# Optimization experiments

Measured on AMD Instinct MI355X. Metric: run time of the kernel, lower is better.

The kernel has to match this reference:

```python
"""Hybrid decoder trunk: 4 layers of parallel head-group token mixing + SwiGLU FFN.

Each layer: RMSNorm -> one combined input projection whose columns are split among
four mixers (chunked causal gMLP spatial gating, multi-scale causal pooling,
sliding-window GQA with attention sinks + shared T5 relative bias, stick-breaking
attention) -> per-mixer output RMSNorm -> concat -> one output projection -> residual;
then RMSNorm -> SwiGLU FFN -> residual. Final RMSNorm.

Input  x: (BATCH, SEQ, D_MODEL) float32. Output: (BATCH, SEQ, D_MODEL).
"""
import math
import jax, jax.numpy as jnp
from jax import lax

D_MODEL = 1024
BATCH = 16
SEQ = 2048
DEPTH = 4

HEAD_DIM = 64
N_MIXERS = 4
GROUP_WIDTH = D_MODEL // N_MIXERS
GROUP_HEADS = GROUP_WIDTH // HEAD_DIM
CHUNK = 128
POOL_WINDOWS = (2, 4, 8, 16)
POOL_GROUPS = len(POOL_WINDOWS)
POOL_GROUP_DIM = GROUP_WIDTH // POOL_GROUPS
WINDOW = 128
SWA_Q_HEADS = GROUP_HEADS
SWA_KV_HEADS = 2
SWA_GROUP = SWA_Q_HEADS // SWA_KV_HEADS
SB_HEADS = GROUP_HEADS
SB_BLOCK = 128
N_BUCKETS = 32
MAX_DISTANCE = 128
D_FF = ((8 * D_MODEL // 3 + 255) // 256) * 256
EPS = 1e-6

IN_SIZES = (GROUP_WIDTH, GROUP_WIDTH, GROUP_WIDTH,
            GROUP_WIDTH, SWA_KV_HEADS * HEAD_DIM, SWA_KV_HEADS * HEAD_DIM,
            GROUP_WIDTH, GROUP_WIDTH, GROUP_WIDTH)
D_IN = sum(IN_SIZES)


def _split_points():
    pts, acc = [], 0
    for s in IN_SIZES[:-1]:
        acc += s
        pts.append(acc)
    return pts


def _rmsnorm(x, g):
    xf = x.astype(jnp.float32)
    y = xf * lax.rsqrt(jnp.mean(xf * xf, axis=-1, keepdims=True) + EPS)
    return (y * g.astype(jnp.float32)).astype(x.dtype)


def _layernorm_noaffine(x):
    xf = x.astype(jnp.float32)
    mu = jnp.mean(xf, axis=-1, keepdims=True)
    xc = xf - mu
    y = xc * lax.rsqrt(jnp.mean(xc * xc, axis=-1, keepdims=True) + EPS)
    return y.astype(x.dtype)


def _chunked_sgu(u, v, w_s, b_s):
    """gMLP spatial gating unit inside 128-position chunks, causal.
    u, v: (B,S,GW); w_s: (H,CHUNK,CHUNK); b_s: (H,CHUNK)."""
    B, S, _ = u.shape
    nc = S // CHUNK
    u = jax.nn.gelu(u)
    v = _layernorm_noaffine(jax.nn.gelu(v).reshape(B, nc, CHUNK, GROUP_HEADS, HEAD_DIM))
    causal = jnp.tril(jnp.ones((CHUNK, CHUNK), w_s.dtype))
    w = w_s * causal[None]
    mix = jnp.einsum('hts,bnshd->bnthd', w, v) + b_s.T[None, None, :, :, None]
    return u * mix.reshape(B, S, GROUP_WIDTH)


def _multiscale_pool(p, w_pool, scale):
    """Trailing-window mean (windows 2,4,8,16 per channel group) minus the token,
    per-group linear map, per-channel scale. p: (B,S,GW)."""
    B, S, _ = p.shape
    pg = p.reshape(B, S, POOL_GROUPS, POOL_GROUP_DIM)
    csum = jnp.cumsum(pg.astype(jnp.float32), axis=1)
    csum = jnp.pad(csum, ((0, 0), (1, 0), (0, 0), (0, 0)))
    t = jnp.arange(S)[:, None]
    win = jnp.array(POOL_WINDOWS, jnp.int32)[None, :]
    start = jnp.maximum(t + 1 - win, 0)
    gidx = jnp.arange(POOL_GROUPS)[None, :]
    window_sum = csum[:, 1:] - csum[:, start, gidx]
    count = (t + 1 - start).astype(jnp.float32)
    pooled = window_sum / count[None, :, :, None]
    y = pooled.astype(p.dtype) - pg
    y = jnp.einsum('bsgc,gcd->bsgd', y, w_pool)
    return y.reshape(B, S, GROUP_WIDTH) * scale


def _t5_bucket(dist):
    """Causal T5 bucketing of distance t - s >= 0 into N_BUCKETS log-spaced buckets."""
    max_exact = N_BUCKETS // 2
    df = jnp.maximum(dist, 1).astype(jnp.float32)
    large = max_exact + (jnp.log(df / max_exact) / math.log(MAX_DISTANCE / max_exact)
                         * (N_BUCKETS - max_exact)).astype(jnp.int32)
    large = jnp.minimum(large, N_BUCKETS - 1)
    return jnp.where(dist < max_exact, dist, large)


def _swa_sink_attention(q, k, v, sinks, rel_bias):
    """Sliding-window (128) GQA with per-head sink logits and T5 bias, banded blocks.
    q: (B,S,GW); k,v: (B,S,KV*HD); sinks: (Hq,); rel_bias: (N_BUCKETS,Hq)."""
    B, S, _ = q.shape
    nb = S // WINDOW
    qb = q.reshape(B, nb, WINDOW, SWA_KV_HEADS, SWA_GROUP, HEAD_DIM)
    kb = k.reshape(B, nb, WINDOW, SWA_KV_HEADS, HEAD_DIM)
    vb = v.reshape(B, nb, WINDOW, SWA_KV_HEADS, HEAD_DIM)
    pad = ((0, 0), (1, 0), (0, 0), (0, 0), (0, 0))
    k2 = jnp.concatenate([jnp.pad(kb, pad)[:, :-1], kb], axis=2)
    v2 = jnp.concatenate([jnp.pad(vb, pad)[:, :-1], vb], axis=2)
    logits = jnp.einsum('bnqhgd,bnkhd->bnhgqk', qb, k2,
                        preferred_element_type=jnp.float32) * (HEAD_DIM ** -0.5)
    dist = (jnp.arange(WINDOW)[:, None] + WINDOW) - jnp.arange(2 * WINDOW)[None, :]
    in_window = (dist >= 0) & (dist < WINDOW)
    bias = rel_bias.astype(jnp.float32)[_t5_bucket(jnp.clip(dist, 0, WINDOW - 1))]
    bias = bias.transpose(2, 0, 1).reshape(SWA_KV_HEADS, SWA_GROUP, WINDOW, 2 * WINDOW)
    not_pad = (jnp.arange(nb)[:, None] > 0) | (jnp.arange(2 * WINDOW)[None, :] >= WINDOW)
    mask = in_window[None] & not_pad[:, None, :]
    logits = jnp.where(mask[None, :, None, None], logits + bias, -1e30)
    sink = jnp.broadcast_to(sinks.astype(jnp.float32).reshape(SWA_KV_HEADS, SWA_GROUP, 1, 1),
                            logits.shape[:-1] + (1,))
    probs = jax.nn.softmax(jnp.concatenate([logits, sink], axis=-1), axis=-1)[..., :-1]
    out = jnp.einsum('bnhgqk,bnkhd->bnqhgd', probs.astype(v.dtype), v2)
    return out.reshape(B, S, GROUP_WIDTH)


def _stick_breaking_attention(q, k, v):
    """Strictly causal stick-breaking attention, swept in 128-query blocks.
    A[t,s] = sigmoid(z_ts) * prod_{s<j<t} (1 - sigmoid(z_tj)), in log space.
    q,k,v: (B,S,GW)."""
    B, S, _ = q.shape
    nb = S // SB_BLOCK
    kh = k.reshape(B, S, SB_HEADS, HEAD_DIM)
    vh = v.reshape(B, S, SB_HEADS, HEAD_DIM)
    qb = q.reshape(B, nb, SB_BLOCK, SB_HEADS, HEAD_DIM).transpose(1, 0, 2, 3, 4)
    key_pos = jnp.arange(S)
    scale = HEAD_DIM ** -0.5

    def block(args):
        qblk, n = args
        z = jnp.einsum('bqhd,bkhd->bhqk', qblk, kh,
                       preferred_element_type=jnp.float32) * scale
        q_pos = n * SB_BLOCK + jnp.arange(SB_BLOCK)
        causal = key_pos[None, :] < q_pos[:, None]
        log_1m = jnp.where(causal, jax.nn.log_sigmoid(-z), 0.0)
        tail = lax.cumsum(log_1m, axis=3, reverse=True) - log_1m
        w = jnp.where(causal, jnp.exp(jax.nn.log_sigmoid(z) + tail), 0.0)
        return jnp.einsum('bhqk,bkhd->bqhd', w.astype(v.dtype), vh)

    out = lax.map(block, (qb, jnp.arange(nb)))
    return out.transpose(1, 0, 2, 3, 4).reshape(B, S, GROUP_WIDTH)


def setup_inputs(seed: int = 0) -> dict:
    key = jax.random.key(seed)
    ks = jax.random.split(key, 16)
    f32 = jnp.float32
    nrm = lambda k, shape, s: jax.random.normal(k, shape, f32) * s
    return {
        "x": jax.random.normal(ks[0], (BATCH, SEQ, D_MODEL), f32),
        "w_in": nrm(ks[1], (DEPTH, D_MODEL, D_IN), D_MODEL ** -0.5),
        "w_out": nrm(ks[2], (DEPTH, D_MODEL, D_MODEL), D_MODEL ** -0.5),
        "sgu_w": nrm(ks[3], (DEPTH, GROUP_HEADS, CHUNK, CHUNK), CHUNK ** -0.5),
        "sgu_b": 1.0 + nrm(ks[4], (DEPTH, GROUP_HEADS, CHUNK), 0.02),
        "pool_w": nrm(ks[5], (DEPTH, POOL_GROUPS, POOL_GROUP_DIM, POOL_GROUP_DIM), POOL_GROUP_DIM ** -0.5),
        "pool_scale": 1.0 + nrm(ks[6], (DEPTH, GROUP_WIDTH), 0.02),
        "swa_sinks": nrm(ks[7], (DEPTH, SWA_Q_HEADS), 1.0),
        "rel_bias": nrm(ks[8], (N_BUCKETS, SWA_Q_HEADS), 0.5),
        "mix_out_gain": 1.0 + nrm(ks[9], (DEPTH, D_MODEL), 0.02),
        "norm_mix": 1.0 + nrm(ks[10], (DEPTH, D_MODEL), 0.02),
        "norm_ffn": 1.0 + nrm(ks[11], (DEPTH, D_MODEL), 0.02),
        "w_gate_up": nrm(ks[12], (DEPTH, D_MODEL, 2 * D_FF), D_MODEL ** -0.5),
        "w_down": nrm(ks[13], (DEPTH, D_FF, D_MODEL), D_FF ** -0.5),
        "norm_final": 1.0 + nrm(ks[14], (D_MODEL,), 0.02),
    }


def reference(x, w_in, w_out, sgu_w, sgu_b, pool_w, pool_scale, swa_sinks, rel_bias,
              mix_out_gain, norm_mix, norm_ffn, w_gate_up, w_down, norm_final):
    B, S, _ = x.shape
    splits = _split_points()
    for l in range(DEPTH):
        h = _rmsnorm(x, norm_mix[l])
        proj = h @ w_in[l]
        a_u, a_v, b_in, c_q, c_k, c_v, d_q, d_k, d_v = jnp.split(proj, splits, axis=-1)
        y_a = _chunked_sgu(a_u, a_v, sgu_w[l], sgu_b[l])
        y_b = _multiscale_pool(b_in, pool_w[l], pool_scale[l])
        y_c = _swa_sink_attention(c_q, c_k, c_v, swa_sinks[l], rel_bias)
        y_d = _stick_breaking_attention(d_q, d_k, d_v)
        ycat = jnp.stack([y_a, y_b, y_c, y_d], axis=2)
        ycat = _rmsnorm(ycat, mix_out_gain[l].reshape(N_MIXERS, GROUP_WIDTH))
        x = x + ycat.reshape(B, S, D_MODEL) @ w_out[l]
        h = _rmsnorm(x, norm_ffn[l])
        gate, up = jnp.split(h @ w_gate_up[l], 2, axis=-1)
        x = x + (jax.nn.silu(gate) * up) @ w_down[l]
    return _rmsnorm(x, norm_final)
```

## Files before the change

kernel.hip:

```cpp
#include <hip/hip_runtime.h>
#include <hip/hip_cooperative_groups.h>
#include <cstdio>
#include <cstdint>
namespace cg = cooperative_groups;
namespace pg8 {
#define PG8_LAS __attribute__((address_space(3)))
typedef unsigned short bf16_t;
typedef short bf16x8 __attribute__((ext_vector_type(8)));
typedef float f32x4 __attribute__((ext_vector_type(4)));
typedef unsigned u32x4 __attribute__((ext_vector_type(4)));
constexpr int BM = 256, BK = 64, HALF = 128, HTB = HALF * BK * 2  , STAGE_BYTES = 8 * HTB, NXCD = 8, WGM = 8;

__host__ __device__ __forceinline__ int lds_byte(int r, int c) { const int st = (r >> 4) * 2 + (c >> 5), rr = r & 15, cc = c & 31, ob = rr * 64 + cc * 2; return st * 1024 + (ob ^ (((ob >> 9) & 1) << 5)); }
__host__ __device__ __forceinline__ void stage_rc(int b, int& R, int& C) { const int st = b / 1024, sb = b % 1024, swz = sb ^ (((sb >> 9) & 1) << 5); R = (st >> 1) * 16 + swz / 64; C = (st & 1) * 32 + (swz % 64) / 2; }
__host__ __device__ __forceinline__ int perm32(int rho) { const int n = rho >> 4, i = rho & 15; return 8 * (i >> 2) + 4 * n + (i & 3); }

struct Unit { int pm, pn; };
struct Gemm { const bf16_t* A; const bf16_t* Bt; int M, N, K; };

struct StaticOrder {
    int nM, nN, nwg, G, c;
    __host__ __device__ void init(int M, int N, int G_, int c_) { nM = M / BM; nN = N / BM; nwg = nM * nN; G = G_; c = c_; }
    __host__ __device__ bool next(int i, Unit& u) const {
        const long L = (long)i * G + c; if (L >= nwg) return false;
// ... 356 lines not shown
#pragma unroll
        for (int i = 0; i < 9; ++i) { const int id = tid + 512 * i, r = id >> 5, cc = id & 31; if (id < 143 * 32) *(LAS u32x4*)(PL + r * YS + 8 * cc) = t[i]; }
    }
    __syncthreads();
    {
        const int tok = tid >> 2, g = tid & 3; const int win = 2 << g; const int tseq = ch * 128 + tok; const int cnt = (tseq + 1 < win) ? (tseq + 1) : win;
        const float inv = 1.0f / (float)cnt;
#pragma unroll 1
        for (int hf = 0; hf < 2; ++hf) {
            const LAS bf16_t* src = PL + (tok + 15) * YS + g * 64 + hf * 32;
            float p0[32], s[32];
#pragma unroll
            for (int i = 0; i < 4; ++i) { const u32x4 t = *(const LAS u32x4*)(src + 8 * i);
                p0[8 * i + 0] = bflo(t.x); p0[8 * i + 1] = bfhi(t.x); p0[8 * i + 2] = bflo(t.y); p0[8 * i + 3] = bfhi(t.y); p0[8 * i + 4] = bflo(t.z); p0[8 * i + 5] = bfhi(t.z); p0[8 * i + 6] = bflo(t.w); p0[8 * i + 7] = bfhi(t.w); }
#pragma unroll
            for (int i = 0; i < 32; ++i) s[i] = p0[i];
#pragma unroll 1
            for (int j = 1; j < cnt; ++j) { const LAS bf16_t* sj = src - j * YS;
#pragma unroll
                for (int i = 0; i < 4; ++i) { const u32x4 t = *(const LAS u32x4*)(sj + 8 * i);
                    s[8 * i + 0] += bflo(t.x); s[8 * i + 1] += bfhi(t.x); s[8 * i + 2] += bflo(t.y); s[8 * i + 3] += bfhi(t.y); s[8 * i + 4] += bflo(t.z); s[8 * i + 5] += bfhi(t.z); s[8 * i + 6] += bflo(t.w); s[8 * i + 7] += bfhi(t.w); } }
#pragma unroll
            for (int i = 0; i < 4; ++i) { u32x4 o; o.x = pk2(s[8 * i + 0] * inv - p0[8 * i + 0], s[8 * i + 1] * inv - p0[8 * i + 1]); o.y = pk2(s[8 * i + 2] * inv - p0[8 * i + 2], s[8 * i + 3] * inv - p0[8 * i + 3]);
                o.z = pk2(s[8 * i + 4] * inv - p0[8 * i + 4], s[8 * i + 5] * inv - p0[8 * i + 5]); o.w = pk2(s[8 * i + 6] * inv - p0[8 * i + 6], s[8 * i + 7] * inv - p0[8 * i + 7]);
                *(LAS u32x4*)(Y + tok * YS + g * 64 + hf * 32 + 8 * i) = o; }
        }
    }
    __syncthreads();
    const int c = lane & 15, q = lane >> 4, wv = tid >> 6;
    const size_t trow = row0 + 16 * wv + c; float ssq = 0.f;
    const LAS bf16_t* ybase = Y + (16 * wv + c) * YS + 8 * q;
    const bf16_t* pbase = pwt + (size_t)c * 64 + 8 * q;
    f32x4 yv[4][4];
#pragma unroll
    for (int g = 0; g < 4; ++g) {
#pragma unroll
        for (int n = 0; n < 4; ++n) yv[g][n] = (f32x4){0.f, 0.f, 0.f, 0.f};
#pragma unroll
        for (int ks = 0; ks < 2; ++ks) { const bf16x8 bfrag = *(const LAS bf16x8*)(ybase + g * 64 + 32 * ks);
#pragma unroll
            for (int n = 0; n < 4; ++n) { const bf16x8 a = *(const bf16x8*)(pbase + (g * 64 + 16 * n) * 64 + 32 * ks); yv[g][n] = MFMA16(a, bfrag, yv[g][n]); } }
#pragma unroll
        for (int n = 0; n < 4; ++n) { const f32x4 sc = *(const f32x4*)(pscale + g * 64 + 16 * n + 4 * q); yv[g][n] = yv[g][n] * sc; ssq += ssq4(yv[g][n]); }
    }
    ssq += __shfl_xor(ssq, 16); ssq += __shfl_xor(ssq, 32);
    const float rs = rsqrtf(ssq * (1.0f / 256.0f) + EPS);
    bf16_t* yrow = ycat + trow * DM + 256 + 4 * q;
#pragma unroll
    for (int g = 0; g < 4; ++g)
#pragma unroll
        for (int n = 0; n < 4; ++n) st4(yrow + g * 64 + 16 * n, yv[g][n] * rs);
}

__device__ __forceinline__ void mixer_C(LAS unsigned char* L, const bf16_t* proj, const float* sinks, const float* rel_bias, bf16_t* ycat, int b, int qb, int tid, int lane, int w) {
    constexpr int KS = 72, SS = 164;
    const int wv = tid >> 6;
    LAS bf16_t* KL = (LAS bf16_t*)L;
    LAS bf16_t* VL = (LAS bf16_t*)(L + 36864);
    LAS float* S = (LAS float*)(L + 76032) + wv * 16 * SS;
    LAS float* BT = (LAS float*)(L + 160000);
    const size_t row0 = (size_t)b * SEQ + qb * 128;
    const int c = lane & 15, q = lane >> 4;
    const size_t trow = row0 + 16 * wv + c;
    const int skey = tid >> 1, shalf = tid & 1; const bool okk = (qb > 0) || (skey >= 128);
    const bf16_t* ksrc = proj + (row0 - 128 + skey) * DIN + 1024 + shalf * 32;
    u32x4 kr[4], vr[4];
#pragma unroll
    for (int i = 0; i < 4; ++i) { kr[i] = (u32x4){0u, 0u, 0u, 0u}; vr[i] = (u32x4){0u, 0u, 0u, 0u}; if (okk) { kr[i] = *(const u32x4*)(ksrc + 8 * i); vr[i] = *(const u32x4*)(ksrc + 128 + 8 * i); } }
    bf16x8 qf[4][2];
#pragma unroll
    for (int j = 0; j < 4; ++j)
#pragma unroll
        for (int ks = 0; ks < 2; ++ks) qf[j][ks] = *(const bf16x8*)(proj + trow * DIN + 768 + j * 64 + 32 * ks + 8 * q);
    {
        const int j = tid >> 7, dist = tid & 127; int bucket = dist;
        if (dist >= 16) { const int lg = 16 + (int)(__logf((float)dist * (1.0f / 16.0f)) / 2.0794415416798357f * 16.0f); bucket = lg < 31 ? lg : 31; }
        BT[j * 128 + dist] = rel_bias[bucket * 4 + j];
        if (tid < 144) *(LAS u32x4*)(VL + 256 * KS + 8 * tid) = (u32x4){0u, 0u, 0u, 0u};
    }
    const LAS bf16_t* kbase = KL + (16 * wv + c) * KS + 8 * q;
    const LAS bf16_t* vbase = VL + (16 * wv + 8 * q + (c >> 2)) * KS + 4 * (c & 3);
    LAS float* swr = S + c * SS + 4 * q;
    const LAS bf16_t* wrd = (const LAS bf16_t*)(S + c * SS) + 8 * q;
    const int row = lane >> 2, seg = lane & 3;
    LAS float* srd = S + row * SS + 40 * seg;
    f32x4 yv[4][4]; float ssq = 0.f;
#pragma unroll
    for (int kvh = 0; kvh < 2; ++kvh) {
        if (kvh) __syncthreads();
#pragma unroll
        for (int i = 0; i < 4; ++i) { *(LAS u32x4*)(KL + skey * KS + shalf * 32 + 8 * i) = kr[i]; *(LAS u32x4*)(VL + skey * KS + shalf * 32 + 8 * i) = vr[i]; }
        __syncthreads();
        if (kvh == 0 && okk) {
#pragma unroll
            for (int i = 0; i < 4; ++i) { kr[i] = *(const u32x4*)(ksrc + 64 + 8 * i); vr[i] = *(const u32x4*)(ksrc + 64 + 128 + 8 * i); } }
#pragma unroll
        for (int g = 0; g < 2; ++g) { const int j = 2 * kvh + g;
#pragma unroll
            for (int kti = 0; kti < 9; ++kti) { f32x4 s = {0.f, 0.f, 0.f, 0.f};
#pragma unroll
                for (int ks = 0; ks < 2; ++ks) { const bf16x8 a = *(const LAS bf16x8*)(kbase + 16 * kti * KS + 32 * ks); s = MFMA16(a, qf[j][ks], s); }
                *(LAS f32x4*)(swr + 16 * kti) = s; }
            LDSWAIT();
            { const float sink = sinks[j]; const LAS float* bt = BT + j * 128;
                int zz; asm volatile("v_mov_b32 %0, 0" : "=v"(zz));
                const int rowz = row + zz; const int klo = (qb > 0) ? (rowz + 1) : max(rowz + 1, 128 - 16 * w), khi = rowz + 128;
                float lg[40]; float mx = sink;
#pragma unroll
                for (int i4 = 0; i4 < 10; ++i4) { const f32x4 sv = *(const LAS f32x4*)(srd + 4 * i4);
#pragma unroll
                    for (int e = 0; e < 4; ++e) { const int kl = 40 * seg + 4 * i4 + e; const int dist = 128 + rowz - kl; const bool valid = (unsigned)(kl - klo) <= (unsigned)(khi - klo);
                        const int dcl = dist & 127; const float bb = bt[dcl];
                        const float v = valid ? (sv[e] + bb) : -1e30f; lg[4 * i4 + e] = v; mx = fmaxf(mx, v); } }
                mx = fmaxf(mx, __shfl_xor(mx, 1)); mx = fmaxf(mx, __shfl_xor(mx, 2));
                float sum = 0.f;
#pragma unroll
                for (int i = 0; i < 40; ++i) { const float p = (lg[i] > -1e29f) ? fexp(lg[i] - mx) : 0.f; lg[i] = p; sum += p; }
                sum += __shfl_xor(sum, 1); sum += __shfl_xor(sum, 2);
                const float inv = 1.0f / (sum + fexp(sink - mx));
                LDSWAIT();
                LAS bf16_t* Wr = (LAS bf16_t*)(S + row * SS) + 40 * seg;
#pragma unroll
                for (int i8 = 0; i8 < 5; ++i8) { u32x4 o; o.x = pk2(lg[8 * i8 + 0] * inv, lg[8 * i8 + 1] * inv); o.y = pk2(lg[8 * i8 + 2] * inv, lg[8 * i8 + 3] * inv); o.z = pk2(lg[8 * i8 + 4] * inv, lg[8 * i8 + 5] * inv); o.w = pk2(lg[8 * i8 + 6] * inv, lg[8 * i8 + 7] * inv);
                    *(LAS u32x4*)(Wr + 8 * i8) = o; }
            }
            LDSWAIT();
#pragma unroll
            for (int n = 0; n < 4; ++n) yv[j][n] = (f32x4){0.f, 0.f, 0.f, 0.f};
#pragma unroll
            for (int ks = 0; ks < 5; ++ks) { const bf16x8 bfrag = *(const LAS bf16x8*)(wrd + 32 * ks);
#pragma unroll
                for (int n = 0; n < 4; ++n) { const bf16x8 a = tr_frag(vbase + 32 * ks * KS + 16 * n, 4 * KS); yv[j][n] = MFMA16(a, bfrag, yv[j][n]); } }
            LDSWAIT();
#pragma unroll
            for (int n = 0; n < 4; ++n) ssq += ssq4(yv[j][n]);
        }
    }
    ssq += __shfl_xor(ssq, 16); ssq += __shfl_xor(ssq, 32);
    const float rs = rsqrtf(ssq * (1.0f / 256.0f) + EPS);
    bf16_t* yrow = ycat + trow * DM + 512 + 4 * q;
#pragma unroll
    for (int j = 0; j < 4; ++j)
#pragma unroll
        for (int n = 0; n < 4; ++n) st4(yrow + j * 64 + 16 * n, yv[j][n] * rs);
}

__device__ __forceinline__ void mixer_D(LAS unsigned char* L, const bf16_t* proj, bf16_t* ycat, int b, int qb64, int tid, int lane, int w) {
    constexpr int KS = 264, SS = 68, WS = 72;
    const int wv = tid >> 6;
    LAS bf16_t* KL = (LAS bf16_t*)L;
    LAS bf16_t* VL = (LAS bf16_t*)(L + 33792);
    LAS float* S = (LAS float*)(L + 67584) + wv * 16 * SS;
    LAS bf16_t* Wl = (LAS bf16_t*)(L + 102400) + wv * 16 * WS;
    LAS float* RED = (LAS float*)(L + 120832);
    volatile LAS unsigned* FLG = (volatile LAS unsigned*)(L + 121344);
    const int rg = wv & 3, hp = wv >> 2, c = lane & 15, q = lane >> 4;
    const size_t seq0 = (size_t)b * SEQ; const size_t trow = seq0 + qb64 * 64 + 16 * rg + c;
    const int skey = tid >> 3, spart = tid & 7;
    const bf16_t* ksrc0 = proj + (seq0 + skey) * DIN + 1536 + spart * 32;
    LAS bf16_t* kdst = KL + skey * KS + spart * 32;
    LAS bf16_t* vdst = VL + skey * KS + spart * 32;
    u32x4 kr[4], vr[4];
    { const bf16_t* ksrc = ksrc0 + (size_t)qb64 * 64 * DIN;
#pragma unroll
        for (int i = 0; i < 4; ++i) { kr[i] = *(const u32x4*)(ksrc + 8 * i); vr[i] = *(const u32x4*)(ksrc + 256 + 8 * i); } }
    bf16x8 qf[2][2];
#pragma unroll
    for (int hh = 0; hh < 2; ++hh)
#pragma unroll
        for (int ks = 0; ks < 2; ++ks) qf[hh][ks] = *(const bf16x8*)(proj + trow * DIN + 1280 + (2 * hp + hh) * 64 + 32 * ks + 8 * q);
    f32x4 acc[2][4];
#pragma unroll
    for (int hh = 0; hh < 2; ++hh)
#pragma unroll
        for (int n = 0; n < 4; ++n) acc[hh][n] = (f32x4){0.f, 0.f, 0.f, 0.f};
    float carry[2] = {0.f, 0.f};
    const int srow = lane >> 2, seg = lane & 3, qloc = 16 * rg + srow;
    const LAS bf16_t* kbase = KL + c * KS + hp * 128 + 8 * q;
    const LAS bf16_t* vbase = VL + (8 * q + (c >> 2)) * KS + hp * 128 + 4 * (c & 3);
    LAS float* swr = S + c * SS + 4 * q;
    const LAS float* srd = S + srow * SS + 16 * seg;
    LAS bf16_t* wwr = Wl + srow * WS + 16 * seg;
    const LAS bf16_t* wrd = Wl + c * WS + 8 * q;
    if (tid < 2) FLG[tid] = 0u;
    int it = 0;
#pragma unroll 1
    for (int kt = qb64; kt >= 0; --kt, ++it) {
        __syncthreads();
        if (it > 0 && FLG[(it - 1) & 1] == 0u) break;
#pragma unroll
        for (int i = 0; i < 4; ++i) { *(LAS u32x4*)(kdst + 8 * i) = kr[i]; *(LAS u32x4*)(vdst + 8 * i) = vr[i]; }
        __syncthreads();
        if (tid == 0) FLG[(it + 1) & 1] = 0u;
        if (kt > 0) {
            const bf16_t* ksrc = ksrc0 + (size_t)(kt - 1) * 64 * DIN;
#pragma unroll
            for (int i = 0; i < 4; ++i) { kr[i] = *(const u32x4*)(ksrc + 8 * i); vr[i] = *(const u32x4*)(ksrc + 256 + 8 * i); } }
        const bool diag = (kt == qb64);
#pragma unroll
        for (int hh = 0; hh < 2; ++hh) {
#pragma unroll
            for (int kti = 0; kti < 4; ++kti) { f32x4 s = {0.f, 0.f, 0.f, 0.f};
#pragma unroll
                for (int ks = 0; ks < 2; ++ks) { const bf16x8 a = *(const LAS bf16x8*)(kbase + 16 * kti * KS + hh * 64 + 32 * ks); s = MFMA16(a, qf[hh][ks], s); }
                *(LAS f32x4*)(swr + 16 * kti) = s; }
            LDSWAIT();
            {
                float z[16], cs[16];
#pragma unroll
                for (int i4 = 0; i4 < 4; ++i4) { const f32x4 sv = *(const LAS f32x4*)(srd + 4 * i4); z[4 * i4 + 0] = sv[0]; z[4 * i4 + 1] = sv[1]; z[4 * i4 + 2] = sv[2]; z[4 * i4 + 3] = sv[3]; }
                float run = 0.f;
#pragma unroll
                for (int i = 15; i >= 0; --i) { const bool valid = !diag || (16 * seg + i < qloc);
                    const float zz = z[i]; const float e = fexp(-fabsf(zz)); const float sp = fmaxf(zz, 0.f) + __logf(1.0f + e);
                    run += valid ? sp : 0.f; cs[i] = run; }
                const int lb = lane & ~3;
                const float t0 = __shfl(run, lb + 0), t1 = __shfl(run, lb + 1), t2 = __shfl(run, lb + 2), t3 = __shfl(run, lb + 3);
                const float off = carry[hh] + (seg < 1 ? t1 : 0.f) + (seg < 2 ? t2 : 0.f) + (seg < 3 ? t3 : 0.f);
                carry[hh] += (t0 + t1) + (t2 + t3);
                float wvv[16];
#pragma unroll
                for (int i = 0; i < 16; ++i) { const bool valid = !diag || (16 * seg + i < qloc); wvv[i] = valid ? fexp(z[i] - (off + cs[i])) : 0.f; }
                u32x4 o0, o1; o0.x = pk2(wvv[0], wvv[1]); o0.y = pk2(wvv[2], wvv[3]); o0.z = pk2(wvv[4], wvv[5]); o0.w = pk2(wvv[6], wvv[7]); o1.x = pk2(wvv[8], wvv[9]); o1.y = pk2(wvv[10], wvv[11]); o1.z = pk2(wvv[12], wvv[13]); o1.w = pk2(wvv[14], wvv[15]);
                *(LAS u32x4*)(wwr) = o0; *(LAS u32x4*)(wwr + 8) = o1;
            }
            LDSWAIT();
#pragma unroll
            for (int ks = 0; ks < 2; ++ks) { const bf16x8 bfrag = *(const LAS bf16x8*)(wrd + 32 * ks);
#pragma unroll
                for (int n = 0; n < 4; ++n) { const bf16x8 a = tr_frag(vbase + 32 * ks * KS + hh * 64 + 16 * n, 4 * KS); acc[hh][n] = MFMA16(a, bfrag, acc[hh][n]); } }
            LDSWAIT();
        }
        if (__builtin_amdgcn_ballot_w64(fminf(carry[0], carry[1]) < 32.0f) != 0ull) { if (lane == 0) FLG[it & 1] = 1u; }
    }
    float ssq = 0.f;
#pragma unroll
    for (int hh = 0; hh < 2; ++hh)
#pragma unroll
        for (int n = 0; n < 4; ++n) ssq += ssq4(acc[hh][n]);
    ssq += __shfl_xor(ssq, 16); ssq += __shfl_xor(ssq, 32);
    __syncthreads();
    if (q == 0) RED[(16 * rg + c) * 2 + hp] = ssq;
    __syncthreads();
    const float tot = RED[(16 * rg + c) * 2 + 0] + RED[(16 * rg + c) * 2 + 1];
    const float rs = rsqrtf(tot * (1.0f / 256.0f) + EPS);
    bf16_t* yrow = ycat + trow * DM + 768 + hp * 128 + 4 * q;
#pragma unroll
    for (int hh = 0; hh < 2; ++hh)
#pragma unroll
        for (int n = 0; n < 4; ++n) st4(yrow + hh * 64 + 16 * n, acc[hh][n] * rs);
}

#define XB_TMO      128
#define XB_XCNT(j)  (256  + 64 * (j))
#define XB_XSUB(j)  (1280 + 64 * (j))
#define XB_XGEN(j)  (2304 + 64 * (j))
#define XB_TOP      3328
#define XB_TOPGEN   3392
#define XCD_BAR_WORDS 3456
#define XB_SPIN_CAP (1u << 18)

__device__ __forceinline__ unsigned xb_ld(unsigned* p)              { return __hip_atomic_load(p, __ATOMIC_RELAXED, __HIP_MEMORY_SCOPE_AGENT); }
__device__ __forceinline__ unsigned xb_add(unsigned* p, unsigned v) { return __hip_atomic_fetch_add(p, v, __ATOMIC_RELAXED, __HIP_MEMORY_SCOPE_AGENT); }
__device__ __forceinline__ unsigned xb_xcc_id() { return (unsigned)__builtin_amdgcn_s_getreg((3 << 11) | 20) & 0xFu; }
#define XB_SPIN(cond, bar) do { unsigned _sp = 0; while (cond) { __builtin_amdgcn_s_sleep(1); \
    if ((++_sp & 255u) == 0u) { if (xb_ld(&(bar)[XB_TMO])) break; if (_sp > XB_SPIN_CAP) { atomicAdd(&(bar)[XB_TMO], 1u); break; } } } } while (0)

struct XcdBarrier {
    unsigned* bar; unsigned x;
    volatile LAS unsigned* st;
};

__device__ __forceinline__ XcdBarrier xcd_barrier_post(unsigned* bar, volatile LAS unsigned* st) {
    XcdBarrier b; b.bar = bar; b.x = xb_xcc_id(); b.st = st;
    if (threadIdx.x == 0) (void)xb_add(&bar[XB_XCNT(b.x)], 1u);
    return b;
}
__device__ __forceinline__ void xcd_barrier_complete(unsigned* bar, unsigned x, unsigned& nloc, unsigned& nx) {
    const unsigned G = gridDim.x * gridDim.y * gridDim.z;
    unsigned sum, cnt, mine, sp = 0u;
    for (;;) {
        sum = 0u; cnt = 0u; mine = 0u;
#pragma unroll
        for (unsigned j = 0; j < 16; ++j) { const unsigned c = xb_ld(&bar[XB_XCNT(j)]); sum += c; cnt += (c > 0u) ? 1u : 0u; mine = (j == x) ? c : mine; }
        if (sum == G) break;
        __builtin_amdgcn_s_sleep(1);
// ... 54 lines not shown
#define REP_P0 1
#endif
    for (int rep0 = 0; rep0 < REP_P0; ++rep0) {
        LAS float* scr = (LAS float*)(L + wave * 16384);
        const int gw = bx * 8 + wave, NGW = G * 8;
        constexpr int I_IN = (DM / 64) * (DIN / 32), I_OUT = (DM / 64) * (DM / 32), I_GU = (DM / 64) * (2 * DFF / 32), I_DN = (DFF / 64) * (DM / 32), I_L = I_IN + I_OUT + I_GU + I_DN;
        for (int it = gw; it < DEPTH * I_L; it += NGW) {
            const int l = it / I_L; int r = it % I_L;
            if (r < I_IN) { transpose_item(p.w_in + (size_t)l * DM * DIN, DM, DIN, Win_t + (size_t)l * DIN * DM, p.norm_mix + l * DM, 1, scr, r, lane); continue; } r -= I_IN;
            if (r < I_OUT) { transpose_item(p.w_out + (size_t)l * DM * DM, DM, DM, Wout_t + (size_t)l * DM * DM, p.mix_out_gain + l * DM, 0, scr, r, lane); continue; } r -= I_OUT;
            if (r < I_GU) { transpose_item(p.w_gate_up + (size_t)l * DM * 2 * DFF, DM, 2 * DFF, Wgu_t + (size_t)l * 2 * DFF * DM, p.norm_ffn + l * DM, 2, scr, r, lane); continue; } r -= I_GU;
            transpose_item(p.w_down + (size_t)l * DFF * DM, DFF, DM, Wdn_t + (size_t)l * DM * DFF, nullptr, 0, scr, r, lane);
        }
        for (int m = 2 * gw; m < M; m += 2 * NGW) {
            const f32x4* xr = (const f32x4*)(p.x + (size_t)m * DM) + lane; u32x2* o8 = (u32x2*)(XB + (size_t)m * DM) + lane; f32x4 v[2][4];
#pragma unroll
            for (int r = 0; r < 2; ++r)
#pragma unroll
                for (int j = 0; j < 4; ++j) v[r][j] = __builtin_nontemporal_load(xr + r * 256 + 64 * j);
#pragma unroll
            for (int r = 0; r < 2; ++r) { float s = 0.f;
#pragma unroll
                for (int j = 0; j < 4; ++j) { const f32x4 t = v[r][j]; s += ssq4(t); u32x2 o; o.x = pk2(t.x, t.y); o.y = pk2(t.z, t.w); o8[r * 256 + 64 * j] = o; }
                s = wave_sum(s);
                if (lane < 4) SSQ[(size_t)(m + r) * 4 + lane] = (lane == 0) ? s : 0.f; }
        }
        const int gt = bx * NTHR + tid, NGT = G * NTHR;
        for (int e = gt; e < DEPTH * 4 * 128 * 128 / 8; e += NGT) { const int s0 = (e & 15) * 8, t = (e >> 4) & 127; const float* src = p.sgu_w + (size_t)e * 8;
            const f32x4 a = *(const f32x4*)src, bq = *(const f32x4*)(src + 4); float v[8] = {a.x, a.y, a.z, a.w, bq.x, bq.y, bq.z, bq.w};
#pragma unroll
            for (int i = 0; i < 8; ++i) v[i] = (s0 + i <= t) ? v[i] : 0.f;
            u32x4 o; o.x = pk2(v[0], v[1]); o.y = pk2(v[2], v[3]); o.z = pk2(v[4], v[5]); o.w = pk2(v[6], v[7]); *(u32x4*)(SGUW + (size_t)e * 8) = o; }
        for (int e = gt; e < DEPTH * 4 * 64 * 64; e += NGT) { const int cc = e & 63, d = (e >> 6) & 63, lg = e >> 12; PWT[e] = f2bf(p.pool_w[((size_t)lg * 64 + cc) * 64 + d]); }
    }
    grid.sync();
    const XcdBarrier xbar = xcd_barrier_post(barw, xst);

    for (int l = 0; l < DEPTH; ++l) {
#ifndef REP_P1
#define REP_P1 1
#endif
#ifndef NO_P1
        for (int rep = 0; rep < REP_P1; ++rep) { int zk; asm volatile("s_mov_b32 %0, 0" : "=s"(zk)); pg8::Gemm g{XB, Win_t + (size_t)l * DIN * DM, M, DIN, DM + zk}; pg8::StaticOrder S; S.init(M, DIN, G + zk, bx); pg8::EpiIn E{PROJ, SSQ};
          pg8::gemm_phase<pg8::EpiIn, pg8::StaticOrder, true, true>(L, g, S, E, zk); }
#endif
        GSYNC();
#ifndef REP_MIX
#define REP_MIX 1
#endif
#ifndef REP_D
#define REP_D 1
#endif
        for (int rep = 0; rep < REP_MIX; ++rep)
        for (int u = bx; u < 256; u += G) { const int b = u >> 4, ch = u & 15;
            __syncthreads();
#ifndef NO_A
            { int zt; asm volatile("v_mov_b32 %0, 0" : "=v"(zt)); const int t2 = tid + zt; mixer_A(L, PROJ, SGUW + (size_t)l * 4 * 128 * 128, p.sgu_b + l * 4 * 128, YCAT, b, ch, t2, t2 & 63, __builtin_amdgcn_readfirstlane(t2 >> 6)); }
#endif
            __syncthreads();
#ifndef NO_B
            { int zt; asm volatile("v_mov_b32 %0, 0" : "=v"(zt)); const int t2 = tid + zt; mixer_B(L, PROJ, PWT + (size_t)l * 4 * 64 * 64, p.pool_scale + l * 256, YCAT, b, ch, t2, t2 & 63, __builtin_amdgcn_readfirstlane(t2 >> 6)); }
#endif
            __syncthreads();
#ifndef NO_C
            { int zt; asm volatile("v_mov_b32 %0, 0" : "=v"(zt)); const int t2 = tid + zt; mixer_C(L, PROJ, p.swa_sinks + l * 4, p.rel_bias, YCAT, b, ch, t2, t2 & 63, __builtin_amdgcn_readfirstlane(t2 >> 6)); }
#endif
            __syncthreads();
#ifndef NO_D
#pragma unroll 1
            for (int hf = 0; hf < 2 * REP_D; ++hf) { int zt; asm volatile("v_mov_b32 %0, 0" : "=v"(zt)); const int t2 = tid + zt; mixer_D(L, PROJ, YCAT, b, (hf & 1) ? 31 - ch : ch, t2, t2 & 63, __builtin_amdgcn_readfirstlane(t2 >> 6)); __syncthreads(); }
#endif
        }
        GSYNC();
#ifndef NO_P3
        { int zk; asm volatile("s_mov_b32 %0, 0" : "=s"(zk)); pg8::Gemm g{YCAT, Wout_t + (size_t)l * DM * DM, M, DM, DM + zk}; pg8::StaticOrder S; S.init(M, DM, G + zk, bx); pg8::EpiRes E{l == 0 ? p.x : nullptr, nullptr, XB, SSQ, (LAS float*)(L + 131072)};
          pg8::gemm_phase<pg8::EpiRes, pg8::StaticOrder, true, true>(L, g, S, E, zk); }
#endif
        GSYNC();
#ifndef REP_P4
#define REP_P4 1
#endif
#ifndef NO_P4
        for (int rep = 0; rep < REP_P4; ++rep) { int zk; asm volatile("s_mov_b32 %0, 0" : "=s"(zk)); pg8::Gemm g{XB, Wgu_t + (size_t)l * 2 * DFF * DM, M, 2 * DFF, DM + zk}; pg8::StaticOrder S; S.init(M, 2 * DFF, G + zk, bx); pg8::EpiGU E{HID, SSQ};
          pg8::gemm_phase<pg8::EpiGU, pg8::StaticOrder, true, true>(L, g, S, E, zk); }
#endif
        GSYNC();
#ifndef NO_P5
        { int zk; asm volatile("s_mov_b32 %0, 0" : "=s"(zk)); pg8::Gemm g{HID, Wdn_t + (size_t)l * DM * DFF, M, DM, DFF + zk}; pg8::StaticOrder S; S.init(M, DM, G + zk, bx); pg8::EpiRes E{nullptr, l == DEPTH - 1 ? p.out : nullptr, XB, SSQ, (LAS float*)(L + 131072)};
          pg8::gemm_phase<pg8::EpiRes, pg8::StaticOrder, true, true>(L, g, S, E, zk); }
#endif
        GSYNC();
    }
    {
        const int gw = bx * 8 + wave, NGW = G * 8;
        for (int m = gw; m < M; m += NGW) { const float rs = rstd_of(SSQ, m); f32x4* xr = (f32x4*)(p.out + (size_t)m * DM) + lane; const f32x4* gr = (const f32x4*)p.norm_final + lane;
#pragma unroll
            for (int j = 0; j < 4; ++j) { const f32x4 v = xr[64 * j], gg = gr[64 * j]; xr[64 * j] = v * rs * gg; } }
    }
}

extern "C" void kernel_launch(void* const* d_in, const int* in_sizes, int n_in, void* d_out, int out_size, void* d_ws, size_t ws_size, hipStream_t stream) {
    static int grid_blocks = 0;
    if (grid_blocks == 0) {
        if (n_in != 15 || in_sizes[0] != M * DM || out_size != M * DM || ws_size < WS_END) { fprintf(stderr, "kernel_launch: unexpected shapes (n_in %d, in0 %d, out %d, ws %zu)\n", n_in, n_in > 0 ? in_sizes[0] : -1, out_size, ws_size); grid_blocks = -1; return; }
        int dev = 0, cus = 0, per_cu = 0;
        hipGetDevice(&dev); hipDeviceGetAttribute(&cus, hipDeviceAttributeMultiprocessorCount, dev);
        if (hipFuncSetAttribute((const void*)fwd_megakernel, hipFuncAttributeMaxDynamicSharedMemorySize, LDS_BYTES) != hipSuccess) { fprintf(stderr, "kernel_launch: hipFuncSetAttribute failed\n"); }
        if (hipOccupancyMaxActiveBlocksPerMultiprocessor(&per_cu, (const void*)fwd_megakernel, NTHR, LDS_BYTES) != hipSuccess || per_cu < 1) { fprintf(stderr, "kernel_launch: occupancy query says %d\n", per_cu); per_cu = 1; }
        (void)hipGetLastError();
        grid_blocks = cus * 1;
        if (grid_blocks <= 0) grid_blocks = 256;
    }
    if (grid_blocks < 0) return;
    Params p{};
    p.x = (const float*)d_in[0]; p.w_in = (const float*)d_in[1]; p.w_out = (const float*)d_in[2]; p.sgu_w = (const float*)d_in[3]; p.sgu_b = (const float*)d_in[4];
    p.pool_w = (const float*)d_in[5]; p.pool_scale = (const float*)d_in[6]; p.swa_sinks = (const float*)d_in[7]; p.rel_bias = (const float*)d_in[8]; p.mix_out_gain = (const float*)d_in[9];
    p.norm_mix = (const float*)d_in[10]; p.norm_ffn = (const float*)d_in[11]; p.w_gate_up = (const float*)d_in[12]; p.w_down = (const float*)d_in[13]; p.norm_final = (const float*)d_in[14];
    p.out = (float*)d_out; p.ws = (unsigned char*)d_ws;
// ... 5 lines not shown
```

Before: 3.571 ms.

## Keep attention scores in registers for SWA and stick-breaking mixers, double-buffer KV

Mixer C now loads both KV heads into LDS at once and does the softmax directly on MFMA accumulator registers, packing probabilities into B fragments instead of round-tripping scores through LDS. Mixer D is reformulated with a sigmoid/product form of stick-breaking (remaining mass tracked multiplicatively across lanes), register-resident weights, double-buffered K/V tiles with prefetch two tiles ahead, and an early-exit test on remaining mass below a small cutoff. The mixer work-unit order is also permuted when the grid is 256 blocks. The aim is to cut LDS traffic and syncs, at the cost of more registers and a changed early-termination criterion that could alter numerics.

```diff
diff --git a/kernel.hip b/kernel.hip
--- a/kernel.hip
+++ b/kernel.hip
@@ -432,89 +432,77 @@
         for (int n = 0; n < 4; ++n) st4(yrow + g * 64 + 16 * n, yv[g][n] * rs);
 }
 
+__device__ __forceinline__ bf16x8 tr_frag_perm(const LAS bf16_t* p, int rows16) {
+    const v4i16_t lo = __builtin_amdgcn_ds_read_tr16_b64_v4i16((LAS v4i16_t*)p);
+    const v4i16_t hi = __builtin_amdgcn_ds_read_tr16_b64_v4i16((LAS v4i16_t*)(p + rows16));
+    return (bf16x8){lo[0], lo[1], lo[2], lo[3], hi[0], hi[1], hi[2], hi[3]};
+}
+__device__ __forceinline__ bf16x8 pack8(const f32x4 a, const f32x4 b) { u32x4 o; o.x = pk2(a[0], a[1]); o.y = pk2(a[2], a[3]); o.z = pk2(b[0], b[1]); o.w = pk2(b[2], b[3]); return __builtin_bit_cast(bf16x8, o); }
+
 __device__ __forceinline__ void mixer_C(LAS unsigned char* L, const bf16_t* proj, const float* sinks, const float* rel_bias, bf16_t* ycat, int b, int qb, int tid, int lane, int w) {
-    constexpr int KS = 72, SS = 164;
+    constexpr int KS = 144;
     const int wv = tid >> 6;
     LAS bf16_t* KL = (LAS bf16_t*)L;
-    LAS bf16_t* VL = (LAS bf16_t*)(L + 36864);
-    LAS float* S = (LAS float*)(L + 76032) + wv * 16 * SS;
-    LAS float* BT = (LAS float*)(L + 160000);
+    LAS bf16_t* VL = (LAS bf16_t*)(L + 73728);
+    LAS float* BT = (LAS float*)(L + 152064);
     const size_t row0 = (size_t)b * SEQ + qb * 128;
     const int c = lane & 15, q = lane >> 4;
     const size_t trow = row0 + 16 * wv + c;
-    const int skey = tid >> 1, shalf = tid & 1; const bool okk = (qb > 0) || (skey >= 128);
-    const bf16_t* ksrc = proj + (row0 - 128 + skey) * DIN + 1024 + shalf * 32;
-    u32x4 kr[4], vr[4];
-#pragma unroll
-    for (int i = 0; i < 4; ++i) { kr[i] = (u32x4){0u, 0u, 0u, 0u}; vr[i] = (u32x4){0u, 0u, 0u, 0u}; if (okk) { kr[i] = *(const u32x4*)(ksrc + 8 * i); vr[i] = *(const u32x4*)(ksrc + 128 + 8 * i); } }
+    {
+        const int skey = tid >> 1, shalf = tid & 1; const bool okk = (qb > 0) || (skey >= 128);
+        const bf16_t* ksrc = proj + (row0 - 128 + skey) * DIN + 1024 + shalf * 64;
+        u32x4 kr[8], vr[8];
+#pragma unroll
+        for (int i = 0; i < 8; ++i) { kr[i] = (u32x4){0u, 0u, 0u, 0u}; vr[i] = (u32x4){0u, 0u, 0u, 0u}; if (okk) { kr[i] = *(const u32x4*)(ksrc + 8 * i); vr[i] = *(const u32x4*)(ksrc + 128 + 8 * i); } }
+        { const int j = tid >> 7, dist = tid & 127; int bucket = dist;
+          if (dist >= 16) { const int lg = 16 + (int)(__logf((float)dist * (1.0f / 16.0f)) / 2.0794415416798357f * 16.0f); bucket = lg < 31 ? lg : 31; }
+          BT[j * 128 + dist] = rel_bias[bucket * 4 + j];
+          if (tid < 288) *(LAS u32x4*)(VL + 256 * KS + 8 * tid) = (u32x4){0u, 0u, 0u, 0u}; }
+#pragma unroll
+        for (int i = 0; i < 8; ++i) { *(LAS u32x4*)(KL + skey * KS + shalf * 64 + 8 * i) = kr[i]; *(LAS u32x4*)(VL + skey * KS + shalf * 64 + 8 * i) = vr[i]; }
+    }
     bf16x8 qf[4][2];
 #pragma unroll
     for (int j = 0; j < 4; ++j)
 #pragma unroll
         for (int ks = 0; ks < 2; ++ks) qf[j][ks] = *(const bf16x8*)(proj + trow * DIN + 768 + j * 64 + 32 * ks + 8 * q);
-    {
-        const int j = tid >> 7, dist = tid & 127; int bucket = dist;
-        if (dist >= 16) { const int lg = 16 + (int)(__logf((float)dist * (1.0f / 16.0f)) / 2.0794415416798357f * 16.0f); bucket = lg < 31 ? lg : 31; }
-        BT[j * 128 + dist] = rel_bias[bucket * 4 + j];
-        if (tid < 144) *(LAS u32x4*)(VL + 256 * KS + 8 * tid) = (u32x4){0u, 0u, 0u, 0u};
-    }
+    __syncthreads();
     const LAS bf16_t* kbase = KL + (16 * wv + c) * KS + 8 * q;
-    const LAS bf16_t* vbase = VL + (16 * wv + 8 * q + (c >> 2)) * KS + 4 * (c & 3);
-    LAS float* swr = S + c * SS + 4 * q;
-    const LAS bf16_t* wrd = (const LAS bf16_t*)(S + c * SS) + 8 * q;
-    const int row = lane >> 2, seg = lane & 3;
-    LAS float* srd = S + row * SS + 40 * seg;
+    const LAS bf16_t* vbase = VL + (16 * wv + 4 * q + (c >> 2)) * KS + 4 * (c & 3);
     f32x4 yv[4][4]; float ssq = 0.f;
 #pragma unroll
-    for (int kvh = 0; kvh < 2; ++kvh) {
-        if (kvh) __syncthreads();
-#pragma unroll
-        for (int i = 0; i < 4; ++i) { *(LAS u32x4*)(KL + skey * KS + shalf * 32 + 8 * i) = kr[i]; *(LAS u32x4*)(VL + skey * KS + shalf * 32 + 8 * i) = vr[i]; }
-        __syncthreads();
-        if (kvh == 0 && okk) {
-#pragma unroll
-            for (int i = 0; i < 4; ++i) { kr[i] = *(const u32x4*)(ksrc + 64 + 8 * i); vr[i] = *(const u32x4*)(ksrc + 64 + 128 + 8 * i); } }
-#pragma unroll
-        for (int g = 0; g < 2; ++g) { const int j = 2 * kvh + g;
-#pragma unroll
-            for (int kti = 0; kti < 9; ++kti) { f32x4 s = {0.f, 0.f, 0.f, 0.f};
-#pragma unroll
-                for (int ks = 0; ks < 2; ++ks) { const bf16x8 a = *(const LAS bf16x8*)(kbase + 16 * kti * KS + 32 * ks); s = MFMA16(a, qf[j][ks], s); }
-                *(LAS f32x4*)(swr + 16 * kti) = s; }
-            LDSWAIT();
-            { const float sink = sinks[j]; const LAS float* bt = BT + j * 128;
-                int zz; asm volatile("v_mov_b32 %0, 0" : "=v"(zz));
-                const int rowz = row + zz; const int klo = (qb > 0) ? (rowz + 1) : max(rowz + 1, 128 - 16 * w), khi = rowz + 128;
-                float lg[40]; float mx = sink;
-#pragma unroll
-                for (int i4 = 0; i4 < 10; ++i4) { const f32x4 sv = *(const LAS f32x4*)(srd + 4 * i4);
-#pragma unroll
-                    for (int e = 0; e < 4; ++e) { const int kl = 40 * seg + 4 * i4 + e; const int dist = 128 + rowz - kl; const bool valid = (unsigned)(kl - klo) <= (unsigned)(khi - klo);
-                        const int dcl = dist & 127; const float bb = bt[dcl];
-                        const float v = valid ? (sv[e] + bb) : -1e30f; lg[4 * i4 + e] = v; mx = fmaxf(mx, v); } }
-                mx = fmaxf(mx, __shfl_xor(mx, 1)); mx = fmaxf(mx, __shfl_xor(mx, 2));
-                float sum = 0.f;
-#pragma unroll
-                for (int i = 0; i < 40; ++i) { const float p = (lg[i] > -1e29f) ? fexp(lg[i] - mx) : 0.f; lg[i] = p; sum += p; }
-                sum += __shfl_xor(sum, 1); sum += __shfl_xor(sum, 2);
-                const float inv = 1.0f / (sum + fexp(sink - mx));
-                LDSWAIT();
-                LAS bf16_t* Wr = (LAS bf16_t*)(S + row * SS) + 40 * seg;
-#pragma unroll
-                for (int i8 = 0; i8 < 5; ++i8) { u32x4 o; o.x = pk2(lg[8 * i8 + 0] * inv, lg[8 * i8 + 1] * inv); o.y = pk2(lg[8 * i8 + 2] * inv, lg[8 * i8 + 3] * inv); o.z = pk2(lg[8 * i8 + 4] * inv, lg[8 * i8 + 5] * inv); o.w = pk2(lg[8 * i8 + 6] * inv, lg[8 * i8 + 7] * inv);
-                    *(LAS u32x4*)(Wr + 8 * i8) = o; }
-            }
-            LDSWAIT();
-#pragma unroll
-            for (int n = 0; n < 4; ++n) yv[j][n] = (f32x4){0.f, 0.f, 0.f, 0.f};
-#pragma unroll
-            for (int ks = 0; ks < 5; ++ks) { const bf16x8 bfrag = *(const LAS bf16x8*)(wrd + 32 * ks);
-#pragma unroll
-                for (int n = 0; n < 4; ++n) { const bf16x8 a = tr_frag(vbase + 32 * ks * KS + 16 * n, 4 * KS); yv[j][n] = MFMA16(a, bfrag, yv[j][n]); } }
-            LDSWAIT();
-#pragma unroll
-            for (int n = 0; n < 4; ++n) ssq += ssq4(yv[j][n]);
-        }
+    for (int j = 0; j < 4; ++j) { const int kvh = j >> 1;
+        f32x4 z[9];
+#pragma unroll
+        for (int kti = 0; kti < 9; ++kti) { z[kti] = (f32x4){0.f, 0.f, 0.f, 0.f};
+#pragma unroll
+            for (int ks = 0; ks < 2; ++ks) { const bf16x8 a = *(const LAS bf16x8*)(kbase + 16 * kti * KS + kvh * 64 + 32 * ks); z[kti] = MFMA16(a, qf[j][ks], z[kti]); } }
+        const float sink = sinks[j]; const LAS float* bt = BT + j * 128;
+        int zz; asm volatile("v_mov_b32 %0, 0" : "=v"(zz));
+        const int cz = c + zz; const int klo = (qb > 0) ? (cz + 1) : max(cz + 1, 128 - 16 * w), khi = cz + 128;
+        float mx = sink;
+#pragma unroll
+        for (int kti = 0; kti < 9; ++kti)
+#pragma unroll
+            for (int r = 0; r < 4; ++r) { const int kl = 16 * kti + 4 * q + r; const int dist = 128 + cz - kl; const bool valid = (unsigned)(kl - klo) <= (unsigned)(khi - klo);
+                const float bb = bt[dist & 127]; const float v = valid ? (z[kti][r] + bb) : -1e30f; z[kti][r] = v; mx = fmaxf(mx, v); }
+        mx = fmaxf(mx, __shfl_xor(mx, 16)); mx = fmaxf(mx, __shfl_xor(mx, 32));
+        float sum = 0.f;
+#pragma unroll
+        for (int kti = 0; kti < 9; ++kti)
+#pragma unroll
+            for (int r = 0; r < 4; ++r) { const float p = (z[kti][r] > -1e29f) ? fexp(z[kti][r] - mx) : 0.f; z[kti][r] = p; sum += p; }
+        sum += __shfl_xor(sum, 16); sum += __shfl_xor(sum, 32);
+        const float inv = 1.0f / (sum + fexp(sink - mx));
+#pragma unroll
+        for (int n = 0; n < 4; ++n) yv[j][n] = (f32x4){0.f, 0.f, 0.f, 0.f};
+#pragma unroll
+        for (int ks = 0; ks < 5; ++ks) { const f32x4 zero4 = {0.f, 0.f, 0.f, 0.f};
+            const bf16x8 bfrag = pack8(z[2 * ks] * inv, (ks < 4) ? (z[(ks < 4) ? 2 * ks + 1 : 0] * inv) : zero4);
+#pragma unroll
+            for (int n = 0; n < 4; ++n) { const bf16x8 a = tr_frag_perm(vbase + 32 * ks * KS + kvh * 64 + 16 * n, 16 * KS); yv[j][n] = MFMA16(a, bfrag, yv[j][n]); } }
+#pragma unroll
+        for (int n = 0; n < 4; ++n) ssq += ssq4(yv[j][n]);
     }
     ssq += __shfl_xor(ssq, 16); ssq += __shfl_xor(ssq, 32);
     const float rs = rsqrtf(ssq * (1.0f / 256.0f) + EPS);
@@ -525,15 +513,17 @@
         for (int n = 0; n < 4; ++n) st4(yrow + j * 64 + 16 * n, yv[j][n] * rs);
 }
 
+#ifndef D_CUT
+#define D_CUT 2.0e-9f
+#endif
 __device__ __forceinline__ void mixer_D(LAS unsigned char* L, const bf16_t* proj, bf16_t* ycat, int b, int qb64, int tid, int lane, int w) {
-    constexpr int KS = 264, SS = 68, WS = 72;
+    constexpr int KS = 272;
+    constexpr int TILE = 64 * KS;
     const int wv = tid >> 6;
     LAS bf16_t* KL = (LAS bf16_t*)L;
-    LAS bf16_t* VL = (LAS bf16_t*)(L + 33792);
-    LAS float* S = (LAS float*)(L + 67584) + wv * 16 * SS;
-    LAS bf16_t* Wl = (LAS bf16_t*)(L + 102400) + wv * 16 * WS;
-    LAS float* RED = (LAS float*)(L + 120832);
-    volatile LAS unsigned* FLG = (volatile LAS unsigned*)(L + 121344);
+    LAS bf16_t* VL = (LAS bf16_t*)(L + 69632);
+    LAS float* RED = (LAS float*)(L + 139264);
+    volatile LAS unsigned* FLG = (volatile LAS unsigned*)(L + 139776);
     const int rg = wv & 3, hp = wv >> 2, c = lane & 15, q = lane >> 4;
     const size_t seq0 = (size_t)b * SEQ; const size_t trow = seq0 + qb64 * 64 + 16 * rg + c;
     const int skey = tid >> 3, spart = tid & 7;
@@ -554,64 +544,74 @@
     for (int hh = 0; hh < 2; ++hh)
 #pragma unroll
         for (int n = 0; n < 4; ++n) acc[hh][n] = (f32x4){0.f, 0.f, 0.f, 0.f};
-    float carry[2] = {0.f, 0.f};
-    const int srow = lane >> 2, seg = lane & 3, qloc = 16 * rg + srow;
+    float rem[2] = {1.f, 1.f};
+    const int qloc = 16 * rg + c;
     const LAS bf16_t* kbase = KL + c * KS + hp * 128 + 8 * q;
-    const LAS bf16_t* vbase = VL + (8 * q + (c >> 2)) * KS + hp * 128 + 4 * (c & 3);
-    LAS float* swr = S + c * SS + 4 * q;
-    const LAS float* srd = S + srow * SS + 16 * seg;
-    LAS bf16_t* wwr = Wl + srow * WS + 16 * seg;
-    const LAS bf16_t* wrd = Wl + c * WS + 8 * q;
-    if (tid < 2) FLG[tid] = 0u;
-    int it = 0;
+    const LAS bf16_t* vbase = VL + (4 * q + (c >> 2)) * KS + hp * 128 + 4 * (c & 3);
+    if (tid < 3) FLG[tid] = 0u;
+#pragma unroll
+    for (int i = 0; i < 4; ++i) { *(LAS u32x4*)(kdst + 8 * i) = kr[i]; *(LAS u32x4*)(vdst + 8 * i) = vr[i]; }
+    if (qb64 > 0) { const bf16_t* ksrc = ksrc0 + (size_t)(qb64 - 1) * 64 * DIN;
+#pragma unroll
+        for (int i = 0; i < 4; ++i) { kr[i] = *(const u32x4*)(ksrc + 8 * i); vr[i] = *(const u32x4*)(ksrc + 256 + 8 * i); } }
+    int it = 0, fprev = 2, fcur = 0, fnext = 1;
 #pragma unroll 1
     for (int kt = qb64; kt >= 0; --kt, ++it) {
         __syncthreads();
-        if (it > 0 && FLG[(it - 1) & 1] == 0u) break;
-#pragma unroll
-        for (int i = 0; i < 4; ++i) { *(LAS u32x4*)(kdst + 8 * i) = kr[i]; *(LAS u32x4*)(vdst + 8 * i) = vr[i]; }
-        __syncthreads();
-        if (tid == 0) FLG[(it + 1) & 1] = 0u;
+        if (it > 0 && FLG[fprev] == 0u) break;
+        const int bo = (it & 1) * TILE, bn = ((it + 1) & 1) * TILE;
         if (kt > 0) {
-            const bf16_t* ksrc = ksrc0 + (size_t)(kt - 1) * 64 * DIN;
-#pragma unroll
-            for (int i = 0; i < 4; ++i) { kr[i] = *(const u32x4*)(ksrc + 8 * i); vr[i] = *(const u32x4*)(ksrc + 256 + 8 * i); } }
+#pragma unroll
+            for (int i = 0; i < 4; ++i) { *(LAS u32x4*)(kdst + bn + 8 * i) = kr[i]; *(LAS u32x4*)(vdst + bn + 8 * i) = vr[i]; }
+            if (kt > 1) { const bf16_t* ksrc = ksrc0 + (size_t)(kt - 2) * 64 * DIN;
+#pragma unroll
+                for (int i = 0; i < 4; ++i) { kr[i] = *(const u32x4*)(ksrc + 8 * i); vr[i] = *(const u32x4*)(ksrc + 256 + 8 * i); } }
+        }
+        if (tid == 0) FLG[fnext] = 0u;
         const bool diag = (kt == qb64);
 #pragma unroll
         for (int hh = 0; hh < 2; ++hh) {
-#pragma unroll
-            for (int kti = 0; kti < 4; ++kti) { f32x4 s = {0.f, 0.f, 0.f, 0.f};
-#pragma unroll
-                for (int ks = 0; ks < 2; ++ks) { const bf16x8 a = *(const LAS bf16x8*)(kbase + 16 * kti * KS + hh * 64 + 32 * ks); s = MFMA16(a, qf[hh][ks], s); }
-                *(LAS f32x4*)(swr + 16 * kti) = s; }
-            LDSWAIT();
-            {
-                float z[16], cs[16];
-#pragma unroll
-                for (int i4 = 0; i4 < 4; ++i4) { const f32x4 sv = *(const LAS f32x4*)(srd + 4 * i4); z[4 * i4 + 0] = sv[0]; z[4 * i4 + 1] = sv[1]; z[4 * i4 + 2] = sv[2]; z[4 * i4 + 3] = sv[3]; }
-                float run = 0.f;
-#pragma unroll
-                for (int i = 15; i >= 0; --i) { const bool valid = !diag || (16 * seg + i < qloc);
-                    const float zz = z[i]; const float e = fexp(-fabsf(zz)); const float sp = fmaxf(zz, 0.f) + __logf(1.0f + e);
-                    run += valid ? sp : 0.f; cs[i] = run; }
-                const int lb = lane & ~3;
-                const float t0 = __shfl(run, lb + 0), t1 = __shfl(run, lb + 1), t2 = __shfl(run, lb + 2), t3 = __shfl(run, lb + 3);
-                const float off = carry[hh] + (seg < 1 ? t1 : 0.f) + (seg < 2 ? t2 : 0.f) + (seg < 3 ? t3 : 0.f);
-                carry[hh] += (t0 + t1) + (t2 + t3);
-                float wvv[16];
-#pragma unroll
-                for (int i = 0; i < 16; ++i) { const bool valid = !diag || (16 * seg + i < qloc); wvv[i] = valid ? fexp(z[i] - (off + cs[i])) : 0.f; }
-                u32x4 o0, o1; o0.x = pk2(wvv[0], wvv[1]); o0.y = pk2(wvv[2], wvv[3]); o0.z = pk2(wvv[4], wvv[5]); o0.w = pk2(wvv[6], wvv[7]); o1.x = pk2(wvv[8], wvv[9]); o1.y = pk2(wvv[10], wvv[11]); o1.z = pk2(wvv[12], wvv[13]); o1.w = pk2(wvv[14], wvv[15]);
-                *(LAS u32x4*)(wwr) = o0; *(LAS u32x4*)(wwr + 8) = o1;
+            f32x4 z[4];
+#pragma unroll
+            for (int kti = 0; kti < 4; ++kti) { z[kti] = (f32x4){0.f, 0.f, 0.f, 0.f};
+#pragma unroll
+                for (int ks = 0; ks < 2; ++ks) { const bf16x8 a = *(const LAS bf16x8*)(kbase + bo + 16 * kti * KS + hh * 64 + 32 * ks); z[kti] = MFMA16(a, qf[hh][ks], z[kti]); } }
+            f32x4 ex[4]; float G[4];
+            if (diag) {
+#pragma unroll
+                for (int kti = 0; kti < 4; ++kti) { float run = 1.f;
+#pragma unroll
+                    for (int r = 3; r >= 0; --r) { const bool valid = (16 * kti + 4 * q + r < qloc);
+                        const float u = fexp(fminf(z[kti][r], 80.f)); const float om = __builtin_amdgcn_rcpf(1.0f + u);
+                        z[kti][r] = valid ? u * om : 0.f; ex[kti][r] = run; run *= valid ? om : 1.f; }
+                    G[kti] = run; }
+            } else {
+#pragma unroll
+                for (int kti = 0; kti < 4; ++kti) { float run = 1.f;
+#pragma unroll
+                    for (int r = 3; r >= 0; --r) { const float u = fexp(fminf(z[kti][r], 80.f)); const float om = __builtin_amdgcn_rcpf(1.0f + u);
+                        z[kti][r] = u * om; ex[kti][r] = run; run *= om; }
+                    G[kti] = run; }
             }
-            LDSWAIT();
-#pragma unroll
-            for (int ks = 0; ks < 2; ++ks) { const bf16x8 bfrag = *(const LAS bf16x8*)(wrd + 32 * ks);
-#pragma unroll
-                for (int n = 0; n < 4; ++n) { const bf16x8 a = tr_frag(vbase + 32 * ks * KS + hh * 64 + 16 * n, 4 * KS); acc[hh][n] = MFMA16(a, bfrag, acc[hh][n]); } }
-            LDSWAIT();
+            float E[4], Tk[4];
+#pragma unroll
+            for (int kti = 0; kti < 4; ++kti) { const float bq = __shfl_xor(G[kti], 16); const float ps = G[kti] * bq; const float c2 = __shfl_xor(ps, 32);
+                E[kti] = ((q & 1) ? 1.f : bq) * ((q < 2) ? c2 : 1.f); Tk[kti] = ps * c2; }
+            const float U2 = Tk[3], U1 = U2 * Tk[2], U0 = U1 * Tk[1];
+            const float cb = rem[hh];
+            const float base[4] = {cb * U0 * E[0], cb * U1 * E[1], cb * U2 * E[2], cb * E[3]};
+            rem[hh] = cb * U0 * Tk[0];
+#pragma unroll
+            for (int kti = 0; kti < 4; ++kti)
+#pragma unroll
+                for (int r = 0; r < 4; ++r) z[kti][r] = z[kti][r] * (base[kti] * ex[kti][r]);
+#pragma unroll
+            for (int ks = 0; ks < 2; ++ks) { const bf16x8 bfrag = pack8(z[2 * ks], z[2 * ks + 1]);
+#pragma unroll
+                for (int n = 0; n < 4; ++n) { const bf16x8 a = tr_frag_perm(vbase + bo + 32 * ks * KS + hh * 64 + 16 * n, 16 * KS); acc[hh][n] = MFMA16(a, bfrag, acc[hh][n]); } }
         }
-        if (__builtin_amdgcn_ballot_w64(fminf(carry[0], carry[1]) < 32.0f) != 0ull) { if (lane == 0) FLG[it & 1] = 1u; }
+        if (__builtin_amdgcn_ballot_w64(fmaxf(rem[0], rem[1]) > D_CUT) != 0ull) { if (lane == 0) FLG[fcur] = 1u; }
+        { const int t = fprev; fprev = fcur; fcur = fnext; fnext = t; }
     }
     float ssq = 0.f;
 #pragma unroll
@@ -772,18 +772,28 @@
 #define REP_D 1
 #endif
         for (int rep = 0; rep < REP_MIX; ++rep)
-        for (int u = bx; u < 256; u += G) { const int b = u >> 4, ch = u & 15;
+        for (int u0 = bx; u0 < 256; u0 += G) {
+            const int u = (G == 256) ? (((u0 & 7) << 5) | (u0 >> 3)) : u0; const int b = u >> 4, ch = u & 15;
             __syncthreads();
+#ifndef REP_A
+#define REP_A 1
+#endif
 #ifndef NO_A
-            { int zt; asm volatile("v_mov_b32 %0, 0" : "=v"(zt)); const int t2 = tid + zt; mixer_A(L, PROJ, SGUW + (size_t)l * 4 * 128 * 128, p.sgu_b + l * 4 * 128, YCAT, b, ch, t2, t2 & 63, __builtin_amdgcn_readfirstlane(t2 >> 6)); }
+            for (int rp = 0; rp < REP_A; ++rp) { __syncthreads(); int zt; asm volatile("v_mov_b32 %0, 0" : "=v"(zt)); const int t2 = tid + zt; mixer_A(L, PROJ, SGUW + (size_t)l * 4 * 128 * 128, p.sgu_b + l * 4 * 128, YCAT, b, ch, t2, t2 & 63, __builtin_amdgcn_readfirstlane(t2 >> 6)); }
 #endif
             __syncthreads();
+#ifndef REP_B
+#define REP_B 1
+#endif
 #ifndef NO_B
-            { int zt; asm volatile("v_mov_b32 %0, 0" : "=v"(zt)); const int t2 = tid + zt; mixer_B(L, PROJ, PWT + (size_t)l * 4 * 64 * 64, p.pool_scale + l * 256, YCAT, b, ch, t2, t2 & 63, __builtin_amdgcn_readfirstlane(t2 >> 6)); }
+            for (int rp = 0; rp < REP_B; ++rp) { __syncthreads(); int zt; asm volatile("v_mov_b32 %0, 0" : "=v"(zt)); const int t2 = tid + zt; mixer_B(L, PROJ, PWT + (size_t)l * 4 * 64 * 64, p.pool_scale + l * 256, YCAT, b, ch, t2, t2 & 63, __builtin_amdgcn_readfirstlane(t2 >> 6)); }
 #endif
             __syncthreads();
+#ifndef REP_C
+#define REP_C 1
+#endif
 #ifndef NO_C
-            { int zt; asm volatile("v_mov_b32 %0, 0" : "=v"(zt)); const int t2 = tid + zt; mixer_C(L, PROJ, p.swa_sinks + l * 4, p.rel_bias, YCAT, b, ch, t2, t2 & 63, __builtin_amdgcn_readfirstlane(t2 >> 6)); }
+            for (int rp = 0; rp < REP_C; ++rp) { __syncthreads(); int zt; asm volatile("v_mov_b32 %0, 0" : "=v"(zt)); const int t2 = tid + zt; mixer_C(L, PROJ, p.swa_sinks + l * 4, p.rel_bias, YCAT, b, ch, t2, t2 & 63, __builtin_amdgcn_readfirstlane(t2 >> 6)); }
 #endif
             __syncthreads();
 #ifndef NO_D
```

New measurement: 3.536 ms. Within noise of the previous version (-1.0%).
